# Optimization experiments

Hardware: AMD Instinct MI355X
Metric: run time of the kernel (lower is better)

## Reference

```python
import jax, jax.numpy as jnp
from jax import lax

D_MODEL = 1024
BATCH = 4
SEQ = 4096
DEPTH = 2

N_AB_LAYERS = (DEPTH + 1) // 2
N_C_LAYERS = DEPTH // 2

RG_WIDTH = D_MODEL
RG_BLOCKS = 8
RG_BLOCK_DIM = RG_WIDTH // RG_BLOCKS
RG_CONV = 4
RG_C = 8.0

HG_WIDTH = D_MODEL
HG_HEAD_DIM = 128
HG_HEADS = HG_WIDTH // HG_HEAD_DIM
HG_CHUNK = 64

AB_IN_WIDTH = 2 * RG_WIDTH + 4 * HG_WIDTH
AB_MIX_WIDTH = RG_WIDTH + HG_WIDTH
AB_SPLITS = [RG_WIDTH, 2 * RG_WIDTH, 2 * RG_WIDTH + HG_WIDTH,
             2 * RG_WIDTH + 2 * HG_WIDTH, 2 * RG_WIDTH + 3 * HG_WIDTH]

RW_WIDTH = 2 * D_MODEL
RW_HEAD_DIM = 64
RW_HEADS = RW_WIDTH // RW_HEAD_DIM
RW_LORA = 64

RMS_EPS = 1e-6
GN_EPS = 64e-5


def rms_norm(x, g):
    x32 = x.astype(jnp.float32)
    y = x32 * lax.rsqrt(jnp.mean(x32 * x32, axis=-1, keepdims=True) + RMS_EPS)
    return (y * g.astype(jnp.float32)).astype(x.dtype)


def causal_depthwise_conv(x, w, b):
    c = x.shape[-1]
    y = lax.conv_general_dilated(
        x, w.astype(x.dtype)[:, None, :], window_strides=(1,),
        padding=[(RG_CONV - 1, 0)], dimension_numbers=("NWC", "WIO", "NWC"),
        feature_group_count=c)
    return y + b.astype(x.dtype)


def rg_lru(x, w_a, b_a, w_x, b_x, lam):
    bsz, s, _ = x.shape
    xb = x.reshape(bsz, s, RG_BLOCKS, RG_BLOCK_DIM)
    gate_r = jax.nn.sigmoid(jnp.einsum("bsnc,ncd->bsnd", xb, w_a).reshape(bsz, s, RG_WIDTH) + b_a)
    gate_i = jax.nn.sigmoid(jnp.einsum("bsnc,ncd->bsnd", xb, w_x).reshape(bsz, s, RG_WIDTH) + b_x)
    log_a = -RG_C * gate_r * jax.nn.softplus(-lam)
    a = jnp.exp(log_a)
    mult = jnp.sqrt(-jnp.expm1(2.0 * log_a))
    u = mult * (gate_i * x)

    def combine(left, right):
        return (left[0] * right[0], right[0] * left[1] + right[1])

    _, h = lax.associative_scan(combine, (a, u), axis=1)
    return h


def hgrn2_mix(q, f_pre, v, lb):
    bsz, s, _ = q.shape
    n = s // HG_CHUNK
    log_f = jnp.log(lb + (1.0 - lb) * jax.nn.sigmoid(f_pre))
    k = (1.0 - lb) * jax.nn.sigmoid(-f_pre)

    def to_chunks(t):
        return t.reshape(bsz, n, HG_CHUNK, HG_HEADS, HG_HEAD_DIM).transpose(0, 3, 1, 2, 4)

    q, k, v, log_f = to_chunks(q), to_chunks(k), to_chunks(v), to_chunks(log_f)
    cum = jnp.cumsum(log_f, axis=3)
    total = cum[:, :, :, -1:, :]
    q_dec = q * jnp.exp(cum)
    k_inv = k * jnp.exp(-cum)
    k_end = k * jnp.exp(total - cum)
    causal = jnp.tril(jnp.ones((HG_CHUNK, HG_CHUNK), dtype=bool))
    scores = jnp.where(causal, jnp.einsum("bhnld,bhnmd->bhnlm", q_dec, k_inv), 0.0)
    o_intra = jnp.einsum("bhnlm,bhnme->bhnle", scores, v)

    def step(state, inp):
        q_c, k_c, v_c, dec_c = inp
        o_c = jnp.einsum("bhld,bhde->bhle", q_c, state)
        state = state * dec_c[..., None] + jnp.einsum("bhld,bhle->bhde", k_c, v_c)
        return state, o_c

    xs = (jnp.moveaxis(q_dec, 2, 0), jnp.moveaxis(k_end, 2, 0), jnp.moveaxis(v, 2, 0),
          jnp.moveaxis(jnp.exp(total[:, :, :, 0, :]), 2, 0))
    state0 = jnp.zeros((bsz, HG_HEADS, HG_HEAD_DIM, HG_HEAD_DIM), jnp.float32)
    _, o_inter = lax.scan(step, state0, xs)
    o = o_intra + jnp.moveaxis(o_inter, 0, 2)
    return o.transpose(0, 2, 3, 1, 4).reshape(bsz, s, HG_HEADS, HG_HEAD_DIM)


def rglru_hgrn2_layer(h, norm_g, w_in, conv_w, conv_b, w_a, b_a, w_x, b_x, lam, lb, hg_g, w_out):
    bsz, s, _ = h.shape
    u = rms_norm(h, norm_g).astype(jnp.float32)
    z = u @ w_in
    xa, ga, q, f_pre, iv, gb = jnp.split(z, AB_SPLITS, axis=-1)
    xa = causal_depthwise_conv(xa, conv_w, conv_b)
    ya = rg_lru(xa, w_a, b_a, w_x, b_x, lam) * jax.nn.silu(ga)
    o = hgrn2_mix(q, f_pre, iv, lb)
    o = o * lax.rsqrt(jnp.mean(o * o, axis=-1, keepdims=True) + RMS_EPS) * hg_g
    yb = o.reshape(bsz, s, HG_WIDTH) * jax.nn.silu(gb)
    out = jnp.concatenate([ya, yb], axis=-1) @ w_out
    return h + out.astype(h.dtype)


def rwkv7_scan(r, decay, k, v, kk, a):
    bsz = r.shape[0]

    def step(state, inp):
        r_t, w_t, k_t, v_t, kk_t, a_t = inp
        s_kk = jnp.einsum("bhvk,bhk->bhv", state, kk_t)
        state = (state * w_t[:, :, None, :]
                 - s_kk[..., None] * (kk_t * a_t)[:, :, None, :]
                 + v_t[..., None] * k_t[:, :, None, :])
        y_t = jnp.einsum("bhvk,bhk->bhv", state, r_t)
        return state, y_t

    xs = tuple(jnp.moveaxis(t, 1, 0) for t in (r, decay, k, v, kk, a))
    state0 = jnp.zeros((bsz, RW_HEADS, RW_HEAD_DIM, RW_HEAD_DIM), jnp.float32)
    _, y = lax.scan(step, state0, xs)
    return jnp.moveaxis(y, 0, 1)


def rwkv7_layer(h, norm_g, mu, w_r, w_k, w_v, w_g, w0, w1, w2, a0, a1, a2,
                k_k, k_a, r_k, lnx_g, lnx_b, w_o):
    bsz, s, _ = h.shape
    u = rms_norm(h, norm_g).astype(jnp.float32)
    delta = jnp.pad(u, ((0, 0), (1, 0), (0, 0)))[:, :-1] - u
    mu = mu.astype(jnp.float32)
    x_r, x_w, x_k, x_v, x_a, x_g = (u + delta * mu[i] for i in range(6))

    def heads(t):
        return t.reshape(bsz, s, RW_HEADS, RW_HEAD_DIM)

    r = x_r @ w_r
    k_raw = x_k @ w_k
    v = x_v @ w_v
    gate = jax.nn.silu(x_g @ w_g)
    w_log = -jax.nn.softplus(-(w0 + jnp.tanh(x_w @ w1) @ w2)) - 0.5
    decay = jnp.exp(-jnp.exp(w_log))
    a = jax.nn.sigmoid(a0 + (x_a @ a1) @ a2)
    kk = heads(k_raw * k_k)
    kk = kk / jnp.maximum(jnp.sqrt(jnp.sum(kk * kk, axis=-1, keepdims=True)), 1e-12)
    k = heads(k_raw * (1.0 + (a - 1.0) * k_a))
    r, v, decay, a = heads(r), heads(v), heads(decay), heads(a)
    y = rwkv7_scan(r, decay, k, v, kk, a)
    mean = jnp.mean(y, axis=-1, keepdims=True)
    var = jnp.mean(jnp.square(y - mean), axis=-1, keepdims=True)
    y = ((y - mean) * lax.rsqrt(var + GN_EPS)).reshape(bsz, s, RW_WIDTH) * lnx_g + lnx_b
    bonus = (jnp.sum(r * k * r_k, axis=-1, keepdims=True) * v).reshape(bsz, s, RW_WIDTH)
    out = ((y + bonus) * gate) @ w_o
    return h + out.astype(h.dtype)


def setup_inputs(seed: int = 0) -> dict:
    key = jax.random.key(seed)
    ks = iter(jax.random.split(key, 40))
    f32 = jnp.float32

    def nrm(shape, scale):
        return jax.random.normal(next(ks), shape, f32) * scale

    x = nrm((BATCH, SEQ, D_MODEL), 1.0)
    ab_norm_g = 1.0 + nrm((N_AB_LAYERS, D_MODEL), 0.02)
    ab_w_in = nrm((N_AB_LAYERS, D_MODEL, AB_IN_WIDTH), D_MODEL ** -0.5)
    rg_conv_w = nrm((N_AB_LAYERS, RG_CONV, RG_WIDTH), RG_CONV ** -0.5)
    rg_conv_b = nrm((N_AB_LAYERS, RG_WIDTH), 0.02)
    rg_w_a = nrm((N_AB_LAYERS, RG_BLOCKS, RG_BLOCK_DIM, RG_BLOCK_DIM), RG_BLOCK_DIM ** -0.5)
    rg_b_a = nrm((N_AB_LAYERS, RG_WIDTH), 0.02)
    rg_w_x = nrm((N_AB_LAYERS, RG_BLOCKS, RG_BLOCK_DIM, RG_BLOCK_DIM), RG_BLOCK_DIM ** -0.5)
    rg_b_x = nrm((N_AB_LAYERS, RG_WIDTH), 0.02)
    a_pow = jax.random.uniform(next(ks), (N_AB_LAYERS, RG_WIDTH), f32, minval=0.9, maxval=0.999)
    p = a_pow ** (1.0 / RG_C)
    rg_lambda = jnp.log(p) - jnp.log1p(-p)
    hg_lb_logits = nrm((N_AB_LAYERS + 1, HG_WIDTH), 0.1)
    hg_norm_g = 1.0 + nrm((N_AB_LAYERS, HG_HEAD_DIM), 0.02)
    ab_w_out = nrm((N_AB_LAYERS, AB_MIX_WIDTH, D_MODEL), AB_MIX_WIDTH ** -0.5)

    c_norm_g = 1.0 + nrm((N_C_LAYERS, D_MODEL), 0.02)
    c_mu = jax.random.uniform(next(ks), (N_C_LAYERS, 6, D_MODEL), f32)
    c_w_r = nrm((N_C_LAYERS, D_MODEL, RW_WIDTH), D_MODEL ** -0.5)
    c_w_k = nrm((N_C_LAYERS, D_MODEL, RW_WIDTH), D_MODEL ** -0.5)
    c_w_v = nrm((N_C_LAYERS, D_MODEL, RW_WIDTH), D_MODEL ** -0.5)
    c_w_g = nrm((N_C_LAYERS, D_MODEL, RW_WIDTH), D_MODEL ** -0.5)
    c_w0 = jnp.linspace(-6.0, -1.0, RW_WIDTH, dtype=f32)[None, :] + nrm((N_C_LAYERS, RW_WIDTH), 0.1)
    c_w1 = nrm((N_C_LAYERS, D_MODEL, RW_LORA), D_MODEL ** -0.5)
    c_w2 = nrm((N_C_LAYERS, RW_LORA, RW_WIDTH), 0.5 * RW_LORA ** -0.5)
    c_a0 = nrm((N_C_LAYERS, RW_WIDTH), 0.1)
    c_a1 = nrm((N_C_LAYERS, D_MODEL, RW_LORA), D_MODEL ** -0.5)
    c_a2 = nrm((N_C_LAYERS, RW_LORA, RW_WIDTH), RW_LORA ** -0.5)
    c_k_k = 0.85 + nrm((N_C_LAYERS, RW_WIDTH), 0.02)
    c_k_a = 1.0 + nrm((N_C_LAYERS, RW_WIDTH), 0.02)
    c_r_k = nrm((N_C_LAYERS, RW_HEADS, RW_HEAD_DIM), 0.1)
    c_lnx_g = 1.0 + nrm((N_C_LAYERS, RW_WIDTH), 0.02)
    c_lnx_b = nrm((N_C_LAYERS, RW_WIDTH), 0.02)
    c_w_o = nrm((N_C_LAYERS, RW_WIDTH, D_MODEL), RW_WIDTH ** -0.5)
    final_g = 1.0 + nrm((D_MODEL,), 0.02)
    return {
        "x": x, "ab_norm_g": ab_norm_g, "ab_w_in": ab_w_in, "rg_conv_w": rg_conv_w,
        "rg_conv_b": rg_conv_b, "rg_w_a": rg_w_a, "rg_b_a": rg_b_a, "rg_w_x": rg_w_x,
# ... rest of the reference not shown
```

## Files before the change

### kernel.hip

```cpp
#define PROBE 0
#include <hip/hip_runtime.h>
#include <hip/hip_cooperative_groups.h>
#include <cstdio>
#include <cstring>
#include <cstdint>
namespace cg = cooperative_groups;
namespace pg8 {
#define PG8_LAS __attribute__((address_space(3)))
typedef unsigned short bf16_t;
typedef short bf16x8 __attribute__((ext_vector_type(8)));
typedef float f32x4 __attribute__((ext_vector_type(4)));
typedef unsigned u32x4 __attribute__((ext_vector_type(4)));
constexpr int BM = 256, BK = 64, HALF = 128, HTB = HALF * BK * 2  , STAGE_BYTES = 8 * HTB, NXCD = 8, WGM = 8;

__host__ __device__ __forceinline__ int lds_byte(int r, int c) { const int st = (r >> 4) * 2 + (c >> 5), rr = r & 15, cc = c & 31, ob = rr * 64 + cc * 2; return st * 1024 + (ob ^ (((ob >> 9) & 1) << 5)); }
__host__ __device__ __forceinline__ void stage_rc(int b, int& R, int& C) { const int st = b / 1024, sb = b % 1024, swz = sb ^ (((sb >> 9) & 1) << 5); R = (st >> 1) * 16 + swz / 64; C = (st & 1) * 32 + (swz % 64) / 2; }
__host__ __device__ __forceinline__ int perm32(int rho) { const int n = rho >> 4, i = rho & 15; return 8 * (i >> 2) + 4 * n + (i & 3); }

struct Unit { int pm, pn; };
struct Gemm { const bf16_t* A; const bf16_t* Bt; int M, N, K, lda; };

struct StaticOrder {
    int nM, nN, nwg, G, c;
    __host__ __device__ void init(int M, int N, int G_, int c_) { nM = M / BM; nN = N / BM; nwg = nM * nN; G = G_; c = c_; }
// ... 340 lines not shown
        tr_item(src + blk * 16384, 128, dst + blk * 16384, 128, nullptr, 0, scr, q >> 2, q & 3, lane);
    }
    bf16_t* U0 = (bf16_t*)((float*)p.out);
    for (int m = gw; m < T; m += ngw) { u32x2 o[4]; rms_row(((const float*)p.in[I_X]) + (size_t)m * D, ((const float*)p.in[I_ABG]), lane, o);
#pragma unroll
        for (int j = 0; j < 4; ++j) *((u32x2*)(U0 + (size_t)m * D) + lane + 64 * j) = o[j]; }
}

__device__ __forceinline__ void rg_a_prefetch(const bf16_t* Z, int unit, int tid, u32x4 (&pre)[3]) {
    const int b = unit >> 9, n = (unit >> 3) & 63, j = unit & 7; const int tok0 = b * SEQ + n * 64, ch0 = j * 128;
#pragma unroll
    for (int q = 0; q < 3; ++q) { const int i = tid + q * NT; const int row = i >> 4, cc = i & 15; pre[q] = (u32x4){0u, 0u, 0u, 0u};
        if (i < 67 * 16 && (n > 0 || row >= 3)) pre[q] = *(const u32x4*)(Z + (size_t)(tok0 - 3 + row) * ZW + ch0 + 8 * cc); }
}
__device__ __forceinline__ void rg_a_unit(const Params& p, LAS unsigned char* lds, int unit, int next_unit, u32x4 (&pre)[3]) {
    OPQ_TID;
    LAS float* XC = (LAS float*)lds; LAS float* AA = (LAS float*)(lds + 32768); LAS bf16_t* XB = (LAS bf16_t*)(lds + 65536); LAS bf16_t* XR = (LAS bf16_t*)(lds + 82944);
    LAS float* SUMP = (LAS float*)(lds + 82944); LAS float* SUMH = SUMP + 512; LAS bf16_t* HT = XB; LAS bf16_t* PT = (LAS bf16_t*)(lds + 87040);
    const int b = unit >> 9, n = (unit >> 3) & 63, j = unit & 7;
    const int tok0 = b * SEQ + n * 64, ch0 = j * 128;
    const bf16_t* Z = (const bf16_t*)(WSP + WS_Z);
#pragma unroll
    for (int q = 0; q < 3; ++q) { const int i = tid + q * NT; if (i < 67 * 16) *(LAS u32x4*)(XR + (i >> 4) * 136 + 8 * (i & 15)) = pre[q]; }
    __syncthreads();
    if (next_unit < 2048) rg_a_prefetch(Z, next_unit, tid, pre);
    const int c = tid & 127, sub = tid >> 7;
    {
        const int ch = ch0 + c;
        const float w0 = ((const float*)p.in[I_CONVW])[ch], w1 = ((const float*)p.in[I_CONVW])[1024 + ch], w2 = ((const float*)p.in[I_CONVW])[2048 + ch], w3 = ((const float*)p.in[I_CONVW])[3072 + ch], cb = ((const float*)p.in[I_CONVB])[ch];
        const LAS bf16_t* xr = XR + (sub * 16) * 136 + c;
        float xm3 = bf2f(xr[0]), xm2 = bf2f(xr[136]), xm1 = bf2f(xr[272]);
#pragma unroll
        for (int i = 0; i < 16; ++i) { const float x = bf2f(xr[(i + 3) * 136]); const float y = w0 * xm3 + w1 * xm2 + w2 * xm1 + w3 * x + cb;
            XC[(sub * 16 + i) * 128 + c] = y; XB[(sub * 16 + i) * 136 + c] = (bf16_t)f2bf(y); xm3 = xm2; xm2 = xm1; xm1 = x; }
    }
    __syncthreads();
    {
        const int fr = lane & 15, fq = lane >> 4;
        const bf16_t* WA = (const bf16_t*)(WSP + WS_RGA) + j * 16384 + (16 * wave + fr) * 128 + 8 * fq;
        const bf16_t* WX = (const bf16_t*)(WSP + WS_RGX) + j * 16384 + (16 * wave + fr) * 128 + 8 * fq;
        f32x4 accA[4], accX[4];
#pragma unroll
        for (int m = 0; m < 4; ++m) { accA[m] = (f32x4){0.f, 0.f, 0.f, 0.f}; accX[m] = (f32x4){0.f, 0.f, 0.f, 0.f}; }
#pragma unroll
        for (int k = 0; k < 4; ++k) { const bf16x8 bA = *(const bf16x8*)(WA + 32 * k), bX = *(const bf16x8*)(WX + 32 * k);
#pragma unroll
            for (int m = 0; m < 4; ++m) { const bf16x8 a = *(const LAS bf16x8*)(XB + (16 * m + fr) * 136 + 32 * k + 8 * fq); accA[m] = MFMA16(a, bA, accA[m]); accX[m] = MFMA16(a, bX, accX[m]); } }
        const int cl = 16 * wave + fr, ch = ch0 + cl;
        const float ba = ((const float*)p.in[I_RGBA])[ch], bx = ((const float*)p.in[I_RGBX])[ch], lam = ((const float*)p.in[I_LAM])[ch];
        const float sp = log1pf(expf(-lam));
#pragma unroll
        for (int m = 0; m < 4; ++m)
#pragma unroll
            for (int r = 0; r < 4; ++r) { const int tk = 16 * m + 4 * fq + r; const float gr = sigmf(accA[m][r] + ba), gi = sigmf(accX[m][r] + bx);
                const float la = -8.0f * gr * sp; const float a = __expf(la); const float mult = __builtin_amdgcn_sqrtf(fmaxf(1.0f - a * a, 0.f));
                const float xc = XC[tk * 128 + cl]; AA[tk * 128 + cl] = a; XC[tk * 128 + cl] = mult * gi * xc; }
    }
    __syncthreads();
    {
        float hl[16], pl[16]; float h = 0.f, P = 1.f;
#pragma unroll
        for (int i = 0; i < 16; ++i) { const float a = AA[(sub * 16 + i) * 128 + c], u = XC[(sub * 16 + i) * 128 + c]; h = a * h + u; P *= a; hl[i] = h; pl[i] = P; }
        SUMP[sub * 128 + c] = P; SUMH[sub * 128 + c] = h;
        __syncthreads();
        float chh = 0.f, cp = 1.f;
#pragma unroll
        for (int s = 0; s < 3; ++s) if (s < sub) { const float sp_ = SUMP[s * 128 + c]; chh = chh * sp_ + SUMH[s * 128 + c]; cp *= sp_; }
#pragma unroll
        for (int i = 0; i < 16; ++i) { HT[(sub * 16 + i) * 136 + c] = (bf16_t)f2bf(hl[i] + pl[i] * chh); PT[(sub * 16 + i) * 136 + c] = (bf16_t)f2bf(pl[i] * cp); }
    }
    __syncthreads();
    {
        bf16_t* HL = (bf16_t*)((float*)p.out) + (size_t)tok0 * D + ch0; bf16_t* PC = HL + (size_t)T * D;
        for (int i = tid; i < 1024; i += NT) { const int row = i >> 4, cc = i & 15;
            *(u32x4*)(HL + (size_t)row * D + 8 * cc) = *(const LAS u32x4*)(HT + row * 136 + 8 * cc); *(u32x4*)(PC + (size_t)row * D + 8 * cc) = *(const LAS u32x4*)(PT + row * 136 + 8 * cc); }
    }
    __syncthreads();
}

__device__ __forceinline__ void hg_a_prefetch(const bf16_t* Z, int unit, int tid, u32x4 (&pre)[6]) {
    const int b = unit >> 9, h = (unit >> 6) & 7, n = unit & 63; const int tok0 = b * SEQ + n * 64;
#pragma unroll
    for (int q = 0; q < 6; ++q) { const int i = tid + q * NT; const int arr = i >> 10, row = (i >> 4) & 63, cc = i & 15; pre[q] = *(const u32x4*)(Z + (size_t)(tok0 + row) * ZW + 2048 + 1024 * arr + h * 128 + 8 * cc); }
}
__device__ __forceinline__ void hg_a_unit(const Params& p, LAS unsigned char* lds, int unit, int next_unit, u32x4 (&pre)[6]) {
    OPQ_TID;
    LAS bf16_t* QD = (LAS bf16_t*)lds; LAS bf16_t* KI = (LAS bf16_t*)(lds + 17408); LAS bf16_t* VR = (LAS bf16_t*)(lds + 34816); LAS bf16_t* VT = (LAS bf16_t*)(lds + 52224);
    LAS bf16_t* SC = (LAS bf16_t*)(lds + 70656); LAS float* ST = (LAS float*)(lds + 79872); LAS bf16_t* OT = VR;
    const int b = unit >> 9, h = (unit >> 6) & 7, n = unit & 63;
    const int tok0 = b * SEQ + n * 64;
    bf16_t* Z = (bf16_t*)(WSP + WS_Z);
    const int fr = lane & 15, fq = lane >> 4;
#pragma unroll
    for (int q = 0; q < 6; ++q) { const int i = tid + q * NT; const int arr = i >> 10, row = (i >> 4) & 63, cc = i & 15;
        *(LAS u32x4*)((arr == 0 ? QD : (arr == 1 ? KI : VR)) + row * 136 + 8 * cc) = pre[q]; }
    __syncthreads();
    {
        const int d = tid & 127, sub = tid >> 7, hd = h * 128 + d;
        const float lb = sigmf(((const float*)p.in[I_LB])[hd] - ((const float*)p.in[I_LB])[1024 + hd]), omlb = 1.0f - lb;
        float q[16], kq[16], cl[16]; unsigned short vv[16]; float run = 0.f;
#pragma unroll
        for (int i = 0; i < 16; ++i) { const int t = sub * 16 + i; const float f = bf2f(KI[t * 136 + d]); const float sg = sigmf(f);
            run += __logf(lb + omlb * sg); cl[i] = run; kq[i] = omlb * (1.0f - sg); q[i] = bf2f(QD[t * 136 + d]); vv[i] = VR[t * 136 + d]; }
        ST[sub * 128 + d] = run;
        __syncthreads();
        float off = 0.f, total = 0.f;
#pragma unroll
        for (int s = 0; s < 4; ++s) { const float x = ST[s * 128 + d]; total += x; if (s < sub) off += x; }
        unsigned ke[8], vp[8];
#pragma unroll
        for (int i = 0; i < 16; ++i) { const float cum = off + cl[i]; const unsigned qd = f2bf(q[i] * __expf(cum)), ki = f2bf(kq[i] * __expf(-cum)), kE = f2bf(kq[i] * __expf(total - cum));
            QD[(sub * 16 + i) * 136 + d] = (bf16_t)qd; KI[(sub * 16 + i) * 136 + d] = (bf16_t)ki;
            if (i & 1) { ke[i >> 1] |= kE << 16; vp[i >> 1] |= (unsigned)vv[i] << 16; } else { ke[i >> 1] = kE; vp[i >> 1] = vv[i]; } }
        *(LAS u32x4*)(VT + d * 72 + sub * 16) = (u32x4){vp[0], vp[1], vp[2], vp[3]}; *(LAS u32x4*)(VT + d * 72 + sub * 16 + 8) = (u32x4){vp[4], vp[5], vp[6], vp[7]};
        bf16_t* tb = Z + (size_t)(tok0 + (d >> 1)) * ZW + h * 128 + (d & 1) * 64 + sub * 16;
        *(u32x4*)(tb + 3072) = (u32x4){ke[0], ke[1], ke[2], ke[3]}; *(u32x4*)(tb + 3072 + 8) = (u32x4){ke[4], ke[5], ke[6], ke[7]};
        *(u32x4*)(tb + 4096) = (u32x4){vp[0], vp[1], vp[2], vp[3]}; *(u32x4*)(tb + 4096 + 8) = (u32x4){vp[4], vp[5], vp[6], vp[7]};
        if (sub == 0) ((float*)(WSP + WS_DEC))[unit * 128 + d] = __expf(total);
    }
    __syncthreads();
    if (next_unit < 2048) hg_a_prefetch(Z, next_unit, tid, pre);
    for (int i = tid; i < 1024; i += NT) { const int row = i >> 4, cc = i & 15; *(u32x4*)(Z + (size_t)(tok0 + row) * ZW + 2048 + h * 128 + 8 * cc) = *(const LAS u32x4*)(QD + row * 136 + 8 * cc); }
    {
        const int lt = wave >> 1;
#pragma unroll
        for (int x = 0; x < 2; ++x) { const int mt = (wave & 1) * 2 + x; f32x4 acc = (f32x4){0.f, 0.f, 0.f, 0.f};
            if (mt <= lt) {
#pragma unroll
                for (int k = 0; k < 4; ++k) { const bf16x8 a = *(const LAS bf16x8*)(QD + (16 * lt + fr) * 136 + 32 * k + 8 * fq), bb = *(const LAS bf16x8*)(KI + (16 * mt + fr) * 136 + 32 * k + 8 * fq); acc = MFMA16(a, bb, acc); } }
#pragma unroll
            for (int r = 0; r < 4; ++r) { const int l = 16 * lt + 4 * fq + r, mm = 16 * mt + fr; SC[l * 72 + mm] = (bf16_t)f2bf(mm <= l ? acc[r] : 0.f); } }
    }
    __syncthreads();
    {
#pragma unroll
        for (int lt = 0; lt < 4; ++lt) { f32x4 acc = (f32x4){0.f, 0.f, 0.f, 0.f};
#pragma unroll
            for (int k = 0; k < 2; ++k) { const bf16x8 a = *(const LAS bf16x8*)(SC + (16 * lt + fr) * 72 + 32 * k + 8 * fq), bb = *(const LAS bf16x8*)(VT + (16 * wave + fr) * 72 + 32 * k + 8 * fq); acc = MFMA16(a, bb, acc); }
#pragma unroll
            for (int r = 0; r < 4; ++r) OT[(16 * lt + 4 * fq + r) * 136 + 16 * wave + fr] = (bf16_t)f2bf(acc[r]); }
    }
    __syncthreads();
    { bf16_t* OI = (bf16_t*)(WSP + WS_OI) + (size_t)tok0 * D + h * 128;
      for (int i = tid; i < 1024; i += NT) { const int row = i >> 4, cc = i & 15; *(u32x4*)(OI + (size_t)row * D + 8 * cc) = *(const LAS u32x4*)(OT + row * 136 + 8 * cc); } }
    __syncthreads();
}

__device__ __forceinline__ void hg_b_item(const Params& p, LAS unsigned char* lds, int item, bool dry = false) {
    OPQ_TID;
    LAS bf16_t* SB = (LAS bf16_t*)lds;
    const int b = item >> 6, h = (item >> 3) & 7, es = item & 7;
    const int fr = lane & 15, fq = lane >> 4;
    const bf16_t* Z = (const bf16_t*)(WSP + WS_Z); bf16_t* OI = (bf16_t*)(WSP + WS_OI); const float* DEC = (const float*)(WSP + WS_DEC);
    for (int i = tid; i < 2 * 16 * 136 / 2; i += NT) ((LAS unsigned*)SB)[i] = 0u;
    __syncthreads();
    f32x4 S = (f32x4){0.f, 0.f, 0.f, 0.f};
    const int eg = 16 * es + fr, dg = 16 * wave + fr;
    const bf16_t* pV = Z + (size_t)(b * SEQ + (eg >> 1)) * ZW + 4096 + h * 128 + (eg & 1) * 64 + 8 * fq;
    const bf16_t* pK = Z + (size_t)(b * SEQ + (dg >> 1)) * ZW + 3072 + h * 128 + (dg & 1) * 64 + 8 * fq;
    const bf16_t* pQ = Z + (size_t)(b * SEQ + 16 * (wave & 3) + fr) * ZW + 2048 + h * 128 + 8 * fq;
    bf16_t* pO = OI + (size_t)(b * SEQ + 16 * (wave & 3) + 4 * fq) * D + h * 128 + 16 * es + fr;
    const float* pD = DEC + (size_t)((b * 8 + h) * 64) * 128 + dg;
    bf16x8 nV[2][2], nK[2][2], nQ[2][4]; float ndec[2]; unsigned short nO[2][4];
#define HGB_LOAD(SET, n_) do { const size_t ro_ = (size_t)(n_) * 64 * ZW; ndec[SET] = pD[(n_) * 128]; \
        _Pragma("unroll") for (int k = 0; k < 2; ++k) { nV[SET][k] = *(const bf16x8*)(pV + ro_ + 32 * k); nK[SET][k] = *(const bf16x8*)(pK + ro_ + 32 * k); } \
        if (wave < 4) { _Pragma("unroll") for (int k = 0; k < 4; ++k) nQ[SET][k] = *(const bf16x8*)(pQ + ro_ + 32 * k); \
            _Pragma("unroll") for (int r = 0; r < 4; ++r) nO[SET][r] = pO[(size_t)((n_) * 64 + r) * D]; } } while (0)
#define HGB_STEP(SET, n) do { \
        const float dec = ndec[SET]; bf16x8 aV[2], bK[2]; \
        _Pragma("unroll") for (int k = 0; k < 2; ++k) { aV[k] = nV[SET][k]; bK[k] = nK[SET][k]; } \
        if (wave < 4) { \
            f32x4 acc = (f32x4){0.f, 0.f, 0.f, 0.f}; \
            _Pragma("unroll") for (int k = 0; k < 4; ++k) { const bf16x8 bb = *(const LAS bf16x8*)(SB + ((n) & 1) * 2176 + fr * 136 + 32 * k + 8 * fq); acc = MFMA16(nQ[SET][k], bb, acc); } \
            _Pragma("unroll") for (int r = 0; r < 4; ++r) { const float nv = bf2f(nO[SET][r]) + acc[r]; if (!dry) pO[(size_t)((n) * 64 + r) * D] = (bf16_t)f2bf(nv); else if (nv == 123456.0f) pO[0] = 0; } \
        } \
        if ((n) + 2 < 64) HGB_LOAD(SET, (n) + 2); \
        S = S * dec; \
        _Pragma("unroll") for (int k = 0; k < 2; ++k) S = MFMA16(aV[k], bK[k], S); \
        _Pragma("unroll") for (int r = 0; r < 4; ++r) SB[(((n) + 1) & 1) * 2176 + (4 * fq + r) * 136 + dg] = (bf16_t)f2bf(S[r]); \
        asm volatile("s_waitcnt lgkmcnt(0)" ::: "memory"); __builtin_amdgcn_s_barrier(); asm volatile("" ::: "memory"); } while (0)
    HGB_LOAD(0, 0); HGB_LOAD(1, 1);
#pragma unroll 1
    for (int n2 = 0; n2 < 64; n2 += 2) { HGB_STEP(0, n2); HGB_STEP(1, n2 + 1); }
#undef HGB_LOAD
#undef HGB_STEP
}
__device__ __forceinline__ void rg_b_unit(const Params& p, int unit) {
    OPQ_TID;
    const int b = unit >> 7, n = (unit >> 1) & 63, ch = (unit & 1) * 512 + 8 * (tid & 63), r8 = tid >> 6;
    const bf16_t* HL = (const bf16_t*)((float*)p.out) + (size_t)b * SEQ * D + ch; const bf16_t* PC = HL + (size_t)T * D;
    bf16_t* Z = (bf16_t*)(WSP + WS_Z) + (size_t)(b * SEQ + n * 64) * ZW + ch;
    float carry[8];
#pragma unroll
    for (int i = 0; i < 8; ++i) carry[i] = 0.f;
    int m0 = 0;
    for (; m0 + 4 <= n; m0 += 4) { u32x4 pp[4], hh4[4];
#pragma unroll
        for (int i = 0; i < 4; ++i) { const size_t o = (size_t)((m0 + i) * 64 + 63) * D; pp[i] = *(const u32x4*)(PC + o); hh4[i] = *(const u32x4*)(HL + o); }
#pragma unroll
        for (int i = 0; i < 4; ++i)
#pragma unroll
            for (int c = 0; c < 4; ++c) { carry[2 * c] = carry[2 * c] * bf2f(pp[i][c] & 0xffffu) + bf2f(hh4[i][c] & 0xffffu); carry[2 * c + 1] = carry[2 * c + 1] * bf2f(pp[i][c] >> 16) + bf2f(hh4[i][c] >> 16); } }
    for (; m0 < n; ++m0) { const size_t o = (size_t)(m0 * 64 + 63) * D; const u32x4 pp = *(const u32x4*)(PC + o), hh4 = *(const u32x4*)(HL + o);
#pragma unroll
        for (int c = 0; c < 4; ++c) { carry[2 * c] = carry[2 * c] * bf2f(pp[c] & 0xffffu) + bf2f(hh4[c] & 0xffffu); carry[2 * c + 1] = carry[2 * c + 1] * bf2f(pp[c] >> 16) + bf2f(hh4[c] >> 16); } }
#pragma unroll 4
    for (int tq = 0; tq < 8; ++tq) { const int t = 8 * tq + r8; const size_t o = (size_t)(n * 64 + t) * D;
        const u32x4 hv = *(const u32x4*)(HL + o), pv = *(const u32x4*)(PC + o), gv = *(const u32x4*)(Z + (size_t)t * ZW + 1024); u32x4 ov;
#pragma unroll
        for (int c = 0; c < 4; ++c) { const float h0 = bf2f(hv[c] & 0xffffu) + bf2f(pv[c] & 0xffffu) * carry[2 * c], h1 = bf2f(hv[c] >> 16) + bf2f(pv[c] >> 16) * carry[2 * c + 1];
            const float g0 = bf2f(gv[c] & 0xffffu), g1 = bf2f(gv[c] >> 16); ov[c] = pk2(h0 * g0 * sigmf(g0), h1 * g1 * sigmf(g1)); }
        *(u32x4*)(Z + (size_t)t * ZW) = ov; }
}
__device__ __forceinline__ float row16_sum_p4(float x) {
    x += __int_as_float(__builtin_amdgcn_update_dpp(0, __float_as_int(x), 0xB1, 0xf, 0xf, true)); x += __int_as_float(__builtin_amdgcn_update_dpp(0, __float_as_int(x), 0x4E, 0xf, 0xf, true));
    x += __int_as_float(__builtin_amdgcn_update_dpp(0, __float_as_int(x), 0x141, 0xf, 0xf, true)); x += __int_as_float(__builtin_amdgcn_update_dpp(0, __float_as_int(x), 0x140, 0xf, 0xf, true)); return x; }
__device__ __forceinline__ void p4_finalize(const Params& p, int G, int bid) {
    OPQ_TID; const int gw = bid * 8 + wave, ngw = G * 8;
    bf16_t* Z = (bf16_t*)(WSP + WS_Z); const bf16_t* OI = (const bf16_t*)(WSP + WS_OI);
    const int l16 = lane & 15, pr = lane >> 4;
    const f32x4 g0 = *(const f32x4*)(((const float*)p.in[I_HGG]) + 8 * l16), g1 = *(const f32x4*)(((const float*)p.in[I_HGG]) + 8 * l16 + 4);
    for (int it = gw; it < T * 2; it += ngw) { const int tok = it >> 1, h = (it & 1) * 4 + pr;
        const u32x4 ov = *(const u32x4*)(OI + (size_t)tok * D + h * 128 + 8 * l16); const u32x4 gv = *(const u32x4*)(Z + (size_t)tok * ZW + 5120 + h * 128 + 8 * l16);
        float o[8], gb[8]; float ss = 0.f;
#pragma unroll
        for (int c = 0; c < 4; ++c) { o[2 * c] = bf2f(ov[c] & 0xffffu); o[2 * c + 1] = bf2f(ov[c] >> 16); gb[2 * c] = bf2f(gv[c] & 0xffffu); gb[2 * c + 1] = bf2f(gv[c] >> 16); ss += o[2 * c] * o[2 * c] + o[2 * c + 1] * o[2 * c + 1]; }
        const float rs = rsqrtf(row16_sum_p4(ss) * (1.0f / 128.0f) + 1e-6f);
        u32x4 w;
#pragma unroll
        for (int c = 0; c < 4; ++c) { const float ga = c < 2 ? g0[2 * c] : g1[2 * c - 4], gbq = c < 2 ? g0[2 * c + 1] : g1[2 * c - 3];
            w[c] = pk2(o[2 * c] * rs * ga * gb[2 * c] * sigmf(gb[2 * c]), o[2 * c + 1] * rs * gbq * gb[2 * c + 1] * sigmf(gb[2 * c + 1])); }
        *(u32x4*)(Z + (size_t)tok * ZW + 1024 + h * 128 + 8 * l16) = w; }
}
__device__ __forceinline__ void p6_prologue(const Params& p, LAS unsigned char* lds, int G, int bid) {
    OPQ_TID; const int gw = bid * 8 + wave, ngw = G * 8;
    LAS float* scr = (LAS float*)(lds + wave * 16384);
    constexpr int IP = 4096, IL = 0, IO = 1024, I2 = 128;
    for (int i = gw * 64 + lane; i < (int)(MiB / 16); i += ngw * 64) ((u32x4*)(WSP + WS_GR))[i] = (u32x4){0u, 0u, 0u, 0u};
    for (int i = gw * 64 + lane; i < (int)(MiB / 32); i += ngw * 64) ((u32x4*)(WSP + WS_XG))[i] = (u32x4){0u, 0u, 0u, 0u};
    for (int it = gw; it < IP + IL + IO + I2; it += ngw) {
        int r = it;
        if (r < IP) { const int pj = r >> 10, q = r & 1023;
            const int muidx = pj == 0 ? 0 : (pj == 1 ? 2 : (pj == 2 ? 3 : 5));
            bf16_t* dst = (bf16_t*)(WSP + WS_WC) + (size_t)(pj * 2048) * 2048;
            tr_item2(((const float*)p.in[I_WR + pj]), 2048, dst, dst + 1024, 2048, ((const float*)p.in[I_MU]) + muidx * 1024, scr, q >> 6, q & 63, lane); continue; }
        r -= IP;
        if (r >= IO) { r -= IO; const int wh = r >> 6, nb = r & 63; tr_item(wh ? ((const float*)p.in[I_A2]) : ((const float*)p.in[I_W2]), 2048, (bf16_t*)(WSP + (wh ? WS_A2T : WS_W2T)), 64, nullptr, 0, scr, 0, nb, lane); continue; }
        tr_item(((const float*)p.in[I_WO]), 1024, (bf16_t*)(WSP + WS_WO), 2048, nullptr, 0, scr, r >> 5, r & 31, lane);
    }
    bf16_t* A2 = (bf16_t*)(WSP + WS_A2);
    const int fr = lane & 15, fq = lane >> 4;
    for (int tile = bid; tile < T / 64; tile += G) {
        const int m0 = tile * 64;
        for (int i = (wave == 0 && (m0 & (SEQ - 1)) != 0) ? -1 : 0; i < 8; ++i) { const int m = (i < 0) ? m0 - 1 : m0 + 8 * wave + i;
            u32x2 o[4]; rms_row(((float*)p.out) + (size_t)m * D, ((const float*)p.in[I_CNG]), lane, o); const int bb = m >> 12, t = m & (SEQ - 1);
            const size_t cr = (size_t)(t >> 11) * PROWS6 + bb * 2048 + (t & 2047);
            const size_t cn = (size_t)((t + 1) >> 11) * PROWS6 + bb * 2048 + ((t + 1) & 2047);
#pragma unroll
            for (int j = 0; j < 4; ++j) { if (i >= 0) *((u32x2*)(A2 + cr * 2048) + lane + 64 * j) = o[j];
                if (t + 1 < SEQ) *((u32x2*)(A2 + cn * 2048 + 1024) + lane + 64 * j) = o[j];
                if (t == 0) *((u32x2*)(A2 + cr * 2048 + 1024) + lane + 64 * j) = (u32x2){0u, 0u}; } }
        __syncthreads();
        { const int t0 = m0 & (SEQ - 1), bb = m0 >> 12; const size_t cr0 = (size_t)(t0 >> 11) * PROWS6 + bb * 2048 + (t0 & 2047);
          const int mt = wave & 3, nh = wave >> 2;
          LAS bf16_t* LA_ = (LAS bf16_t*)lds; LAS bf16_t* LB_ = (LAS bf16_t*)(lds + 64 * 264 * 2);
          const bf16_t* ga = A2 + cr0 * 2048; const bf16_t* gb = (const bf16_t*)(WSP + WS_WL);
          u32x4 pa_[4], pb_[8];
#define LORA_LOAD(kc) do { _Pragma("unroll") for (int q = 0; q < 4; ++q) { const int i = tid + q * NT; pa_[q] = *(const u32x4*)(ga + (size_t)(i >> 5) * 2048 + (kc) * 256 + 8 * (i & 31)); } \
              _Pragma("unroll") for (int q = 0; q < 8; ++q) { const int i = tid + q * NT; pb_[q] = *(const u32x4*)(gb + (size_t)(i >> 5) * 2048 + (kc) * 256 + 8 * (i & 31)); } } while (0)
          LORA_LOAD(0);
          f32x4 acc[4];
#pragma unroll
          for (int nt = 0; nt < 4; ++nt) acc[nt] = (f32x4){0.f, 0.f, 0.f, 0.f};
#pragma unroll 1
          for (int kc = 0; kc < 8; ++kc) {
#pragma unroll
              for (int q = 0; q < 4; ++q) { const int i = tid + q * NT; *(LAS u32x4*)(LA_ + (i >> 5) * 264 + 8 * (i & 31)) = pa_[q]; }
#pragma unroll
              for (int q = 0; q < 8; ++q) { const int i = tid + q * NT; *(LAS u32x4*)(LB_ + (i >> 5) * 264 + 8 * (i & 31)) = pb_[q]; }
              __syncthreads();
              if (kc + 1 < 8) LORA_LOAD(kc + 1);
#pragma unroll
              for (int ks = 0; ks < 8; ++ks) { const bf16x8 a = *(const LAS bf16x8*)(LA_ + (16 * mt + fr) * 264 + 32 * ks + 8 * fq);
#pragma unroll
                  for (int nt = 0; nt < 4; ++nt) { const bf16x8 bfr = *(const LAS bf16x8*)(LB_ + (64 * nh + 16 * nt + fr) * 264 + 32 * ks + 8 * fq); acc[nt] = MFMA16(a, bfr, acc[nt]); } }
              __syncthreads();
          }
#undef LORA_LOAD
          bf16_t* dstb = (bf16_t*)(WSP + (nh ? WS_LA : WS_LW));
#pragma unroll
          for (int nt = 0; nt < 4; ++nt)
#pragma unroll
              for (int r = 0; r < 4; ++r) { const float v = acc[nt][r]; dstb[(cr0 + 16 * mt + 4 * fq + r) * 64 + 16 * nt + fr] = (bf16_t)f2bf(nh ? v : tanhf(v)); } }
        __syncthreads();
    }
}
template <int CTRL> __device__ __forceinline__ float dpp_add(float x) { const int y = __builtin_amdgcn_update_dpp(0, __float_as_int(x), CTRL, 0xf, 0xf, true); return x + __int_as_float(y); }
__device__ __forceinline__ f32x4 bf4(u32x2 v) { return (f32x4){bf2f(v.x & 0xffffu), bf2f(v.x >> 16), bf2f(v.y & 0xffffu), bf2f(v.y >> 16)}; }
__device__ __forceinline__ float afma(float a, float b, float c) { float d; asm("v_fma_f32 %0, %1, %2, %3" : "=v"(d) : "v"(a), "v"(b), "v"(c)); return d; }
__device__ __forceinline__ float anfma(float a, float b, float c) { float d; asm("v_fma_f32 %0, -%1, %2, %3" : "=v"(d) : "v"(a), "v"(b), "v"(c)); return d; }
__device__ __forceinline__ float amul(float a, float b) { float d; asm("v_mul_f32 %0, %1, %2" : "=v"(d) : "v"(a), "v"(b)); return d; }
__device__ __forceinline__ f32x2 pkmul(f32x2 a, f32x2 b) { f32x2 d; asm("v_pk_mul_f32 %0, %1, %2" : "=v"(d) : "v"(a), "v"(b)); return d; }
__device__ __forceinline__ f32x2 pkfma(f32x2 a, f32x2 b, f32x2 c) { f32x2 d; asm("v_pk_fma_f32 %0, %1, %2, %3" : "=v"(d) : "v"(a), "v"(b), "v"(c)); return d; }
__device__ __forceinline__ f32x2 pkmul_bl(f32x2 s, f32x2 b) { f32x2 d; asm("v_pk_mul_f32 %0, %1, %2 op_sel_hi:[0,1]" : "=v"(d) : "v"(s), "v"(b)); return d; }
__device__ __forceinline__ f32x2 pknfma_bl(f32x2 s, f32x2 b, f32x2 c) { f32x2 d; asm("v_pk_fma_f32 %0, %1, %2, %3 op_sel_hi:[0,1,1] neg_lo:[1,0,0] neg_hi:[1,0,0]" : "=v"(d) : "v"(s), "v"(b), "v"(c)); return d; }
#define VPKMUL(d, a, b) asm volatile("v_pk_mul_f32 %0, %1, %2" : "=v"(d) : "v"(a), "v"(b))
#define VPKFMA(d, a, b, c) asm volatile("v_pk_fma_f32 %0, %1, %2, %3" : "=v"(d) : "v"(a), "v"(b), "v"(c))
#define VPKMULBL(d, s, b) asm volatile("v_pk_mul_f32 %0, %1, %2 op_sel_hi:[0,1]" : "=v"(d) : "v"(s), "v"(b))
#define VPKNFMABL(d, s, b, c) asm volatile("v_pk_fma_f32 %0, %1, %2, %3 op_sel_hi:[0,1,1] neg_lo:[1,0,0] neg_hi:[1,0,0]" : "=v"(d) : "v"(s), "v"(b), "v"(c))
#define VADD(d, a, b) asm volatile("v_add_f32 %0, %1, %2" : "=v"(d) : "v"(a), "v"(b))
#define VDPP1(x) asm volatile("v_add_f32_dpp %0, %0, %0 quad_perm:[1,0,3,2] row_mask:0xf bank_mask:0xf bound_ctrl:1" : "+v"(x))
#define VDPP2(x) asm volatile("v_add_f32_dpp %0, %0, %0 quad_perm:[2,3,0,1] row_mask:0xf bank_mask:0xf bound_ctrl:1" : "+v"(x))
#define VDPP3(x) asm volatile("v_add_f32_dpp %0, %0, %0 row_half_mirror row_mask:0xf bank_mask:0xf bound_ctrl:1" : "+v"(x))
constexpr int RSTR = 68;
constexpr int REC_ARR = 32 * RSTR;
constexpr int REC_BUF = 5 * REC_ARR;
constexpr int L_REC = 0, L_YY = 87040, L_VV = 103424, L_GG = 119808, L_RKP = 136192, L_SSP = 137216, L_STT = 137728, L_CST = 137984;
constexpr int PROWS = 8192;
#define SCAN_BAR do { asm volatile("s_waitcnt lgkmcnt(0)" ::: "memory"); __builtin_amdgcn_s_barrier(); asm volatile("" ::: "memory"); } while (0)
__device__ __forceinline__ void scan_half(const Params& p, LAS unsigned char* lds, int pi, int rh, int pass) {
    OPQ_TID;
    LAS float* REC = (LAS float*)(lds + L_REC); LAS float* YY = (LAS float*)(lds + L_YY); LAS float* VV = (LAS float*)(lds + L_VV); LAS float* GG = (LAS float*)(lds + L_GG);
    LAS float* RKP = (LAS float*)(lds + L_RKP); LAS float* SSP = (LAS float*)(lds + L_SSP); LAS float* STT = (LAS float*)(lds + L_STT); LAS float* CST = (LAS float*)(lds + L_CST);
    const int b = pi >> 5, hg = pi & 31, colg = hg * 64;
    const bf16_t* Rb = (const bf16_t*)(WSP + WS_R); const bf16_t* Kb = Rb + (size_t)PROWS * 2048; bf16_t* Vb = (bf16_t*)(WSP + WS_V); const bf16_t* Gb = Vb + (size_t)PROWS * 2048;
    const bf16_t* LWb = (const bf16_t*)(WSP + WS_LW) + (size_t)pass * PROWS * 64; const bf16_t* LAb = (const bf16_t*)(WSP + WS_LA) + (size_t)pass * PROWS * 64;
    unsigned long long* GR = (unsigned long long*)(WSP + WS_GR);
    const size_t rowb = (size_t)b * 2048;
    __syncthreads();
    if (tid < 64) { CST[tid] = ((const float*)p.in[I_W0])[colg + tid]; CST[64 + tid] = ((const float*)p.in[I_A0])[colg + tid]; CST[128 + tid] = ((const float*)p.in[I_KK])[colg + tid]; CST[192 + tid] = ((const float*)p.in[I_KA])[colg + tid]; CST[256 + tid] = ((const float*)p.in[I_RK])[colg + tid];
                    CST[320 + tid] = ((const float*)p.in[I_LNG])[colg + tid]; CST[384 + tid] = ((const float*)p.in[I_LNB])[colg + tid]; }
    __syncthreads();
    const int fr = lane & 15, fq = lane >> 4;
    if (wave < 4) {
        const int j = lane & 7, rowl = 8 * wave + (lane >> 3);
        float* stp = (float*)(WSP + WS_ST) + ((size_t)(pi * 64 + 32 * rh + rowl)) * 64 + 8 * j;
        f32x2 P01 = (f32x2){0.f, 0.f}, P23 = P01, P45 = P01, P67 = P01;
        if (pass == 1) { const f32x4 a = *(const f32x4*)stp, c = *(const f32x4*)(stp + 4); P01 = a.xy; P23 = a.zw; P45 = c.xy; P67 = c.zw; }
// ... 307 lines not shown
```

Measured before the change: 1.812 ms.

## Batch HGRN2 inter-chunk state recurrence into groups of 16 with deferred output

The HGRN2 inter-chunk recurrence used to have only 4 of 8 waves compute each chunk's output contribution, with a block barrier after every one of the 64 chunk steps. Now each wave runs 16 state steps back to back and stores every intermediate state in LDS. After one barrier, all 8 waves split the 16 deferred Q·S output updates, two chunks per wave. This cuts barriers from 64 to 8 per item, keeps all waves busy on the output matmuls and removes the LDS zero-init. The cost is more LDS (16 state buffers) and the loss of the explicit double-buffered prefetch of V/K/Q loads.

New measurement: 1.786 ms. About the same (-1.4%).

```diff
diff --git a/kernel.hip b/kernel.hip
--- a/kernel.hip
+++ b/kernel.hip
@@ -516,38 +516,43 @@
     const int b = item >> 6, h = (item >> 3) & 7, es = item & 7;
     const int fr = lane & 15, fq = lane >> 4;
     const bf16_t* Z = (const bf16_t*)(WSP + WS_Z); bf16_t* OI = (bf16_t*)(WSP + WS_OI); const float* DEC = (const float*)(WSP + WS_DEC);
-    for (int i = tid; i < 2 * 16 * 136 / 2; i += NT) ((LAS unsigned*)SB)[i] = 0u;
-    __syncthreads();
     f32x4 S = (f32x4){0.f, 0.f, 0.f, 0.f};
     const int eg = 16 * es + fr, dg = 16 * wave + fr;
     const bf16_t* pV = Z + (size_t)(b * SEQ + (eg >> 1)) * ZW + 4096 + h * 128 + (eg & 1) * 64 + 8 * fq;
     const bf16_t* pK = Z + (size_t)(b * SEQ + (dg >> 1)) * ZW + 3072 + h * 128 + (dg & 1) * 64 + 8 * fq;
-    const bf16_t* pQ = Z + (size_t)(b * SEQ + 16 * (wave & 3) + fr) * ZW + 2048 + h * 128 + 8 * fq;
-    bf16_t* pO = OI + (size_t)(b * SEQ + 16 * (wave & 3) + 4 * fq) * D + h * 128 + 16 * es + fr;
+    const bf16_t* pQ = Z + (size_t)(b * SEQ + fr) * ZW + 2048 + h * 128 + 8 * fq;
+    bf16_t* pO = OI + (size_t)(b * SEQ + 4 * fq) * D + h * 128 + 16 * es + fr;
     const float* pD = DEC + (size_t)((b * 8 + h) * 64) * 128 + dg;
-    bf16x8 nV[2][2], nK[2][2], nQ[2][4]; float ndec[2]; unsigned short nO[2][4];
-#define HGB_LOAD(SET, n_) do { const size_t ro_ = (size_t)(n_) * 64 * ZW; ndec[SET] = pD[(n_) * 128]; \
-        _Pragma("unroll") for (int k = 0; k < 2; ++k) { nV[SET][k] = *(const bf16x8*)(pV + ro_ + 32 * k); nK[SET][k] = *(const bf16x8*)(pK + ro_ + 32 * k); } \
-        if (wave < 4) { _Pragma("unroll") for (int k = 0; k < 4; ++k) nQ[SET][k] = *(const bf16x8*)(pQ + ro_ + 32 * k); \
-            _Pragma("unroll") for (int r = 0; r < 4; ++r) nO[SET][r] = pO[(size_t)((n_) * 64 + r) * D]; } } while (0)
-#define HGB_STEP(SET, n) do { \
-        const float dec = ndec[SET]; bf16x8 aV[2], bK[2]; \
-        _Pragma("unroll") for (int k = 0; k < 2; ++k) { aV[k] = nV[SET][k]; bK[k] = nK[SET][k]; } \
-        if (wave < 4) { \
-            f32x4 acc = (f32x4){0.f, 0.f, 0.f, 0.f}; \
-            _Pragma("unroll") for (int k = 0; k < 4; ++k) { const bf16x8 bb = *(const LAS bf16x8*)(SB + ((n) & 1) * 2176 + fr * 136 + 32 * k + 8 * fq); acc = MFMA16(nQ[SET][k], bb, acc); } \
-            _Pragma("unroll") for (int r = 0; r < 4; ++r) { const float nv = bf2f(nO[SET][r]) + acc[r]; if (!dry) pO[(size_t)((n) * 64 + r) * D] = (bf16_t)f2bf(nv); else if (nv == 123456.0f) pO[0] = 0; } \
-        } \
-        if ((n) + 2 < 64) HGB_LOAD(SET, (n) + 2); \
-        S = S * dec; \
-        _Pragma("unroll") for (int k = 0; k < 2; ++k) S = MFMA16(aV[k], bK[k], S); \
-        _Pragma("unroll") for (int r = 0; r < 4; ++r) SB[(((n) + 1) & 1) * 2176 + (4 * fq + r) * 136 + dg] = (bf16_t)f2bf(S[r]); \
-        asm volatile("s_waitcnt lgkmcnt(0)" ::: "memory"); __builtin_amdgcn_s_barrier(); asm volatile("" ::: "memory"); } while (0)
-    HGB_LOAD(0, 0); HGB_LOAD(1, 1);
+    __syncthreads();
 #pragma unroll 1
-    for (int n2 = 0; n2 < 64; n2 += 2) { HGB_STEP(0, n2); HGB_STEP(1, n2 + 1); }
-#undef HGB_LOAD
-#undef HGB_STEP
+    for (int G16 = 0; G16 < 4; ++G16) {
+#pragma unroll 8
+        for (int g = 0; g < 16; ++g) { const int n = 16 * G16 + g; const size_t ro = (size_t)n * 64 * ZW;
+            const float dec = pD[n * 128];
+            bf16x8 aV[2], bK[2];
+#pragma unroll
+            for (int k = 0; k < 2; ++k) { aV[k] = *(const bf16x8*)(pV + ro + 32 * k); bK[k] = *(const bf16x8*)(pK + ro + 32 * k); }
+#pragma unroll
+            for (int r = 0; r < 4; ++r) SB[g * 2176 + (4 * fq + r) * 136 + dg] = (bf16_t)f2bf(S[r]);
+            S = S * dec;
+#pragma unroll
+            for (int k = 0; k < 2; ++k) S = MFMA16(aV[k], bK[k], S); }
+        asm volatile("s_waitcnt lgkmcnt(0)" ::: "memory"); __builtin_amdgcn_s_barrier(); asm volatile("" ::: "memory");
+#pragma unroll
+        for (int c2 = 0; c2 < 2; ++c2) { const int g = wave + 8 * c2, nB = 16 * G16 + g; const size_t roB = (size_t)nB * 64 * ZW;
+            bf16x8 bS[4];
+#pragma unroll
+            for (int k = 0; k < 4; ++k) bS[k] = *(const LAS bf16x8*)(SB + g * 2176 + fr * 136 + 32 * k + 8 * fq);
+#pragma unroll
+            for (int lt = 0; lt < 4; ++lt) { f32x4 acc = (f32x4){0.f, 0.f, 0.f, 0.f}; unsigned short oO[4];
+#pragma unroll
+                for (int r = 0; r < 4; ++r) oO[r] = pO[(size_t)(nB * 64 + 16 * lt + r) * D];
+#pragma unroll
+                for (int k = 0; k < 4; ++k) { const bf16x8 a = *(const bf16x8*)(pQ + roB + (size_t)(16 * lt) * ZW + 32 * k); acc = MFMA16(a, bS[k], acc); }
+#pragma unroll
+                for (int r = 0; r < 4; ++r) { const float nv = bf2f(oO[r]) + acc[r]; if (!dry) pO[(size_t)(nB * 64 + 16 * lt + r) * D] = (bf16_t)f2bf(nv); else if (nv == 123456.0f) pO[0] = 0; } } }
+        asm volatile("s_waitcnt lgkmcnt(0)" ::: "memory"); __builtin_amdgcn_s_barrier(); asm volatile("" ::: "memory");
+    }
 }
 __device__ __forceinline__ void rg_b_unit(const Params& p, int unit) {
     OPQ_TID;
```
